# Optimization experiments

Measured on AMD Instinct MI355X. Metric: run time of the kernel, lower is better.

Reference implementation:

```python
import jax
import jax.numpy as jnp
from jax import lax
import numpy as np

D_MODEL = 2048
BATCH = 8
SEQ = 4096
DEPTH = 4
DEC_BATCH = 1
DEC_SEQ = 16384

HEAD_DIM = 128
LRU_WIDTH = 512
LRU_BLOCKS = 4
CONV_WIDTH = 4
CONV_LEFT = 2
LRU_C = 8.0
DIL_HEADS = 6
DIL_PATTERNS = ((128, 1), (512, 4), (2048, 16))
SWA_HEADS = 6
SWA_KV_HEADS = 2
SWA_WINDOW = 128
DIL_WIDTH = DIL_HEADS * HEAD_DIM
SWA_WIDTH = SWA_HEADS * HEAD_DIM
SWA_KV_WIDTH = SWA_KV_HEADS * HEAD_DIM
MIX_WIDTH = LRU_WIDTH + DIL_WIDTH + SWA_WIDTH
IN_SPLITS = tuple(int(c) for c in np.cumsum([LRU_WIDTH, LRU_WIDTH, DIL_WIDTH, DIL_WIDTH, DIL_WIDTH, SWA_WIDTH, SWA_KV_WIDTH]))
IN_WIDTH = IN_SPLITS[-1] + SWA_KV_WIDTH
GROUP_SPLITS = (LRU_WIDTH, LRU_WIDTH + DIL_WIDTH)
N_MEM = 256
MEM_HEADS = 4
MEM_WIDTH = MEM_HEADS * HEAD_DIM
D_FF = 4 * D_MODEL
EPS = 1e-6


def rms_norm(x, g):
    xf = x.astype(jnp.float32)
    y = xf * lax.rsqrt(jnp.mean(xf * xf, axis=-1, keepdims=True) + EPS)
    return (y * g.astype(jnp.float32)).astype(x.dtype)


def alibi_slopes(n):
    return jnp.asarray([2.0 ** (-8.0 * (i + 1) / n) for i in range(n)], dtype=jnp.float32)


def banded_attention(q, k, v, window, dist_scale, slopes):
    b, L, hq, dh = q.shape
    hkv = k.shape[2]
    rep = hq // hkv
    w = window
    nb = -(-L // w)
    lp = nb * w
    qb = jnp.pad(q, ((0, 0), (0, lp - L), (0, 0), (0, 0))).reshape(b, nb, w, hkv, rep, dh)
    pad_kv = ((0, 0), (w, lp - L + w), (0, 0), (0, 0))

    def key_blocks(t):
        tp = jnp.pad(t, pad_kv)
        return jnp.concatenate([tp[:, o * w:o * w + lp].reshape(b, nb, w, hkv, dh) for o in range(3)], axis=2)

    kb = key_blocks(k)
    vb = key_blocks(v)
    scores = jnp.einsum('bnqgrd,bnkgd->bngrqk', qb, kb, preferred_element_type=jnp.float32) * (dh ** -0.5)
    qi = jnp.arange(w)[:, None]
    kj = jnp.arange(3 * w)[None, :]
    rel = kj - w - qi
    k_pos = jnp.arange(nb)[:, None, None] * w + kj[None] - w
    valid = (jnp.abs(rel)[None] <= w) & (k_pos >= 0) & (k_pos < L)
    dist = (dist_scale * jnp.abs(rel)).astype(jnp.float32)
    bias = -slopes.reshape(hkv, rep)[:, :, None, None] * dist[None, None]
    logits = jnp.where(valid[None, :, None, None], scores + bias[None, None], -jnp.inf)
    m = jnp.max(logits, axis=-1)
    p = jnp.exp(logits - m[..., None])
    s = jnp.sum(p, axis=-1)
    o = jnp.einsum('bngrqk,bnkgd->bnqgrd', p.astype(v.dtype), vb, preferred_element_type=jnp.float32)
    o = o / s.transpose(0, 1, 4, 2, 3)[..., None]
    o = o.reshape(b, lp, hq, dh)[:, :L].astype(q.dtype)
    m = m.transpose(0, 1, 4, 2, 3).reshape(b, lp, hq)[:, :L]
    s = s.transpose(0, 1, 4, 2, 3).reshape(b, lp, hq)[:, :L]
    return o, m, s


def _linear_combine(c1, c2):
    a1, b1 = c1
    a2, b2 = c2
    return a1 * a2, a2 * b1 + b2


def rg_lru_mixer(xa, gate, conv_w, conv_b, wa, ba, wx, bx, lam):
    b, s, c = xa.shape
    xp = jnp.pad(xa, ((0, 0), (CONV_LEFT, CONV_WIDTH - 1 - CONV_LEFT), (0, 0)))
    xc = conv_b + sum(conv_w[j] * xp[:, j:j + s] for j in range(CONV_WIDTH))
    xc = xc.astype(jnp.float32)
    xblk = xc.reshape(b, s, LRU_BLOCKS, c // LRU_BLOCKS)
    h_total = jnp.zeros_like(xc)
    for direction in range(2):
        r = jax.nn.sigmoid(jnp.einsum('bsnd,nde->bsne', xblk, wa[direction]).reshape(b, s, c) + ba[direction])
        i = jax.nn.sigmoid(jnp.einsum('bsnd,nde->bsne', xblk, wx[direction]).reshape(b, s, c) + bx[direction])
        log_a = -LRU_C * r * jax.nn.softplus(-lam[direction].astype(jnp.float32))
        a = jnp.exp(log_a)
        u = jnp.sqrt(-jnp.expm1(2.0 * log_a)) * (i * xc)
        _, h = lax.associative_scan(_linear_combine, (a, u), axis=1, reverse=(direction == 1))
        h_total = h_total + h
    return (h_total * jax.nn.gelu(gate.astype(jnp.float32))).astype(xa.dtype)


def dilated_attention(q, k, v):
    b, s, nh, dh = q.shape
    slopes = alibi_slopes(nh)
    outs, ms, dens = [], [], []
    for window, d in DIL_PATTERNS:
        n = s // d

        def strided(t):
            return t.reshape(b, n, d, nh, dh).transpose(0, 2, 1, 3, 4).reshape(b * d, n, nh, dh)

        o, m, den = banded_attention(strided(q), strided(k), strided(v), window // (2 * d), d, slopes)
        outs.append(o.reshape(b, d, n, nh, dh).transpose(0, 2, 1, 3, 4).reshape(b, s, nh, dh))
        ms.append(m.reshape(b, d, n, nh).transpose(0, 2, 1, 3).reshape(b, s, nh))
        dens.append(den.reshape(b, d, n, nh).transpose(0, 2, 1, 3).reshape(b, s, nh))
    o = jnp.stack(outs).astype(jnp.float32)
    m = jnp.stack(ms)
    den = jnp.stack(dens)
    wgt = den * jnp.exp(m - jnp.max(m, axis=0))
    return (jnp.sum(wgt[..., None] * o, axis=0) / jnp.sum(wgt, axis=0)[..., None]).astype(q.dtype)


def windowed_gqa_sink(q, k, v, sink):
    o, m, den = banded_attention(q, k, v, SWA_WINDOW, 1, alibi_slopes(q.shape[2]))
    factor = jax.nn.sigmoid(m + jnp.log(den) - sink.astype(jnp.float32))
    return (o.astype(jnp.float32) * factor[..., None]).astype(q.dtype)


def parallel_mixer(h, w_in, conv_w, conv_b, lru_wa, lru_ba, lru_wx, lru_bx, lru_lam, swa_sink, group_norm, w_out):
    b, s, _ = h.shape
    proj = jnp.einsum('bsd,de->bse', h, w_in)
    xa, gate, qb, kb, vb, qc, kc, vc = jnp.split(proj, IN_SPLITS, axis=-1)
    ya = rg_lru_mixer(xa, gate, conv_w, conv_b, lru_wa, lru_ba, lru_wx, lru_bx, lru_lam)
    yb = dilated_attention(qb.reshape(b, s, DIL_HEADS, HEAD_DIM), kb.reshape(b, s, DIL_HEADS, HEAD_DIM),
                           vb.reshape(b, s, DIL_HEADS, HEAD_DIM)).reshape(b, s, DIL_WIDTH)
    yc = windowed_gqa_sink(qc.reshape(b, s, SWA_HEADS, HEAD_DIM), kc.reshape(b, s, SWA_KV_HEADS, HEAD_DIM),
                           vc.reshape(b, s, SWA_KV_HEADS, HEAD_DIM), swa_sink).reshape(b, s, SWA_WIDTH)
    g_a, g_b, g_c = jnp.split(group_norm, GROUP_SPLITS)
    y = jnp.concatenate([rms_norm(ya, g_a), rms_norm(yb, g_b), rms_norm(yc, g_c)], axis=-1)
    return jnp.einsum('bse,ed->bsd', y, w_out)


def memory_cross_attention(h, mem_n, w_mq, w_mk, w_mv, w_mo):
    b, s, _ = h.shape
    q = jnp.einsum('bsd,de->bse', h, w_mq).reshape(b, s, MEM_HEADS, HEAD_DIM)
    k = jnp.einsum('bmd,de->bme', mem_n, w_mk).reshape(b, -1, MEM_HEADS, HEAD_DIM)
    v = jnp.einsum('bmd,de->bme', mem_n, w_mv).reshape(b, -1, MEM_HEADS, HEAD_DIM)
    scores = jnp.einsum('bshd,bmhd->bhsm', q, k, preferred_element_type=jnp.float32) * (HEAD_DIM ** -0.5)
    p = jax.nn.softmax(scores, axis=-1)
    o = jnp.einsum('bhsm,bmhd->bshd', p.astype(v.dtype), v).reshape(b, s, MEM_WIDTH)
    return jnp.einsum('bse,ed->bsd', o, w_mo)


def squared_relu_mlp(h, w_ff1, w_ff2):
    u = jnp.square(jax.nn.relu(jnp.einsum('bsd,df->bsf', h, w_ff1)))
    return jnp.einsum('bsf,fd->bsd', u, w_ff2)


def trunk(x, mem, weights):
    (mix_norm_pre, mix_norm_post, w_in, conv_w, conv_b, lru_wa, lru_ba, lru_wx, lru_bx, lru_lam,
     swa_sink, group_norm, w_out, mem_norm_pre, mem_norm_post, mem_kv_norm, w_mq, w_mk, w_mv, w_mo,
     ffn_norm_pre, ffn_norm_post, w_ff1, w_ff2) = weights
    for l in range(DEPTH):
        y = parallel_mixer(rms_norm(x, mix_norm_pre[l]), w_in[l], conv_w[l], conv_b[l], lru_wa[l], lru_ba[l],
                           lru_wx[l], lru_bx[l], lru_lam[l], swa_sink[l], group_norm[l], w_out[l])
        x = x + rms_norm(y, mix_norm_post[l])
        y = memory_cross_attention(rms_norm(x, mem_norm_pre[l]), rms_norm(mem, mem_kv_norm[l]),
                                   w_mq[l], w_mk[l], w_mv[l], w_mo[l])
        x = x + rms_norm(y, mem_norm_post[l])
        y = squared_relu_mlp(rms_norm(x, ffn_norm_pre[l]), w_ff1[l], w_ff2[l])
        x = x + rms_norm(y, ffn_norm_post[l])
    return x


def setup_inputs(seed: int = 0) -> dict:
    key = jax.random.key(seed)
    ks = iter(jax.random.split(key, 40))

    def nrm(shape, fan_in):
        return jax.random.normal(next(ks), shape, jnp.float32) * (fan_in ** -0.5)

    def gain(shape):
        return 1.0 + 0.05 * jax.random.normal(next(ks), shape, jnp.float32)

    def small(shape, scale=0.01):
        return scale * jax.random.normal(next(ks), shape, jnp.float32)

    blk = LRU_WIDTH // LRU_BLOCKS
    x_prompt = jax.random.normal(next(ks), (BATCH, SEQ, D_MODEL), jnp.float32)
    x_sample = jax.random.normal(next(ks), (DEC_BATCH, DEC_SEQ, D_MODEL), jnp.float32)
    mem_prompt = jax.random.normal(next(ks), (BATCH, N_MEM, D_MODEL), jnp.float32)
    mem_sample = jax.random.normal(next(ks), (DEC_BATCH, N_MEM, D_MODEL), jnp.float32)
    a0 = jax.random.uniform(next(ks), (DEPTH, 2, LRU_WIDTH), jnp.float32, 0.9, 0.999)
    lru_lam = jnp.log(a0) - jnp.log1p(-a0)
    return {
        'x_prompt': x_prompt,
        'x_sample': x_sample,
        'mem_prompt': mem_prompt,
        'mem_sample': mem_sample,
        'mix_norm_pre': gain((DEPTH, D_MODEL)),
        'mix_norm_post': gain((DEPTH, D_MODEL)),
        'w_in': nrm((DEPTH, D_MODEL, IN_WIDTH), D_MODEL),
        'conv_w': nrm((DEPTH, CONV_WIDTH, LRU_WIDTH), CONV_WIDTH),
        'conv_b': small((DEPTH, LRU_WIDTH)),
        'lru_wa': nrm((DEPTH, 2, LRU_BLOCKS, blk, blk), blk),
        'lru_ba': small((DEPTH, 2, LRU_WIDTH)),
        'lru_wx': nrm((DEPTH, 2, LRU_BLOCKS, blk, blk), blk),
        'lru_bx': small((DEPTH, 2, LRU_WIDTH)),
        'lru_lam': lru_lam,
        'swa_sink': jax.random.normal(next(ks), (DEPTH, SWA_HEADS), jnp.float32),
# ... rest of the reference not shown
```

## Files before the change

kernel.hip:

```cpp
#include <hip/hip_runtime.h>
#include <cstdio>
#include <cstdint>
namespace pg8 {
#define PG8_LAS __attribute__((address_space(3)))
typedef unsigned short bf16_t;
typedef short bf16x8 __attribute__((ext_vector_type(8)));
typedef float f32x4 __attribute__((ext_vector_type(4)));
typedef unsigned u32x4 __attribute__((ext_vector_type(4)));
constexpr int BM = 256, BK = 64, HALF = 128, HTB = HALF * BK * 2  , STAGE_BYTES = 8 * HTB, NXCD = 8, WGM = 8;

__host__ __device__ __forceinline__ int lds_byte(int r, int c) { const int st = (r >> 4) * 2 + (c >> 5), rr = r & 15, cc = c & 31, ob = rr * 64 + cc * 2; return st * 1024 + (ob ^ (((ob >> 9) & 1) << 5)); }
__host__ __device__ __forceinline__ void stage_rc(int b, int& R, int& C) { const int st = b / 1024, sb = b % 1024, swz = sb ^ (((sb >> 9) & 1) << 5); R = (st >> 1) * 16 + swz / 64; C = (st & 1) * 32 + (swz % 64) / 2; }
__host__ __device__ __forceinline__ int perm32(int rho) { const int n = rho >> 4, i = rho & 15; return 8 * (i >> 2) + 4 * n + (i & 3); }

struct Unit { int pm, pn; };
struct Gemm { const bf16_t* A; const bf16_t* Bt; int M, N, K; };

struct StaticOrder {
    int nM, nN, nwg, G, c;
    __host__ __device__ void init(int M, int N, int G_, int c_) { nM = M / BM; nN = N / BM; nwg = nM * nN; G = G_; c = c_; }
    __host__ __device__ bool next(int i, Unit& u) const {
        const long L = (long)i * G + c; if (L >= nwg) return false;
        int wgid = (int)L; { const int q = nwg / NXCD, r = nwg % NXCD, xcd = wgid % NXCD, off = wgid / NXCD; wgid = (xcd < r ? xcd * (q + 1) : r * (q + 1) + (xcd - r) * q) + off; }
        const int nig = WGM * nN, gid = wgid / nig, fm = gid * WGM, gsz = (nM - fm) < WGM ? (nM - fm) : WGM;
        u.pm = fm + ((wgid % nig) % gsz); u.pn = (wgid % nig) / gsz; return true;
    }
    __device__ __forceinline__ void a_ready(const Unit&) const {}
    __device__ __forceinline__ void done(const Unit&) const {}
};

__device__ __forceinline__ unsigned cvt_pk_bf16(float lo, float hi) { unsigned r; asm volatile("v_cvt_pk_bf16_f32 %0, %1, %2" : "=v"(r) : "v"(lo), "v"(hi)); return r; }
template <int ACT  > struct EpiBf16 {
    static constexpr bool PERM = true, AFTER_DRAIN = false;
    bf16_t* O; int ldc; const float* bias; const float* rs;
    __device__ __forceinline__ void fused(f32x4 (&)[2][2][4][2], const Unit&, int, int, int, int, PG8_LAS unsigned char*, int, int) const {}
    __device__ __forceinline__ void operator()(const f32x4 (&acc)[2][2][4][2], const Unit& u, int wr, int wc, int fr, int fq) const {
        const int row0 = u.pm * BM + wr * 64 + fr; const int colt = u.pn * BM; bf16_t* base = O;
        const int col0 = colt + wc * 32 + 8 * fq;
        f32x4 bv[2][2];
#pragma unroll
        for (int bj = 0; bj < 2; ++bj)
#pragma unroll
            for (int n = 0; n < 2; ++n) bv[bj][n] = bias ? *(const f32x4*)(bias + col0 + bj * HALF + 4 * n) : (f32x4){0.f, 0.f, 0.f, 0.f};
#pragma unroll
        for (int ai = 0; ai < 2; ++ai)
#pragma unroll
            for (int m = 0; m < 4; ++m) { bf16_t* rowp = base + (size_t)(row0 + ai * HALF + m * 16) * ldc + col0; const float sc = rs ? rs[row0 + ai * HALF + m * 16] : 1.f;
#pragma unroll
                for (int bj = 0; bj < 2; ++bj) { f32x4 v0 = (acc[ai][bj][m][0] + bv[bj][0]) * sc, v1 = (acc[ai][bj][m][1] + bv[bj][1]) * sc;
                    if (ACT == 1) {
#pragma unroll
                        for (int j = 0; j < 4; ++j) { const float a = fmaxf(v0[j], 0.f), b = fmaxf(v1[j], 0.f); v0[j] = a * a; v1[j] = b * b; } }
                    u32x4 w; w.x = cvt_pk_bf16(v0[0], v0[1]); w.y = cvt_pk_bf16(v0[2], v0[3]); w.z = cvt_pk_bf16(v1[0], v1[1]); w.w = cvt_pk_bf16(v1[2], v1[3]);
                    *(u32x4*)(rowp + bj * HALF) = w; } }
    }
};

template <class Epi, class Sched, bool ALIGN_EPI = false, bool SP2 = false>
__device__ __forceinline__ void gemm_phase(PG8_LAS unsigned char* lds, const Gemm g, const Sched& S, const Epi& E, const int tid_in) {
    int tid_ = tid_in; asm volatile("" : "+v"(tid_));
    const int tid = tid_, wid = __builtin_amdgcn_readfirstlane(tid >> 6), lane = tid & 63, wr = wid >> 2, wc = wid & 3, fr = lane & 15, fq = lane >> 4;
    const int K = g.K, nt = K / BK;
    unsigned voffA[2], voffB[2];
#pragma unroll
    for (int i = 0; i < 2; ++i) { int R, C; stage_rc(tid * 16 + i * 8192, R, C); const int Rb = Epi::PERM ? ((R & ~31) + perm32(R & 31)) : R;
        voffA[i] = (unsigned)(R * K + C) * 2u; voffB[i] = (unsigned)(Rb * K + C) * 2u; }
    const size_t kstep = (size_t)(BK * 2);
    const size_t hstep = (size_t)HALF * K * 2;
    const size_t tstep = 2 * hstep;
    const unsigned ldsw = (unsigned)wid * 1024u;
    const int aoff = lds_byte(wr * 64 + fr, fq * 8), boff = lds_byte(wc * 32 + fr, fq * 8);
#define PG8_SA(b, h) (((b) * 2 + (h)) * HTB)
#define PG8_SB(b, h) ((4 + (b) * 2 + (h)) * HTB)
#define PG8_STAGE(bufoff, gbase, voff) do { _Pragma("unroll") for (int _i = 0; _i < 2; ++_i) \
        __builtin_amdgcn_global_load_lds((const unsigned*)((const char*)(gbase) + (voff)[_i]), (PG8_LAS unsigned*)(lds + (bufoff) + ldsw + _i * 8192), 16, 0, 0); } while (0)
#define PG8_LDA(dst, b, h) do { _Pragma("unroll") for (int m = 0; m < 4; ++m) _Pragma("unroll") for (int k = 0; k < 2; ++k) dst[m][k] = *(const PG8_LAS bf16x8*)(lds + PG8_SA(b, h) + aoff + m * 2048 + k * 1024); } while (0)
#define PG8_LDB(dst, b, h) do { _Pragma("unroll") for (int n = 0; n < 2; ++n) _Pragma("unroll") for (int k = 0; k < 2; ++k) dst[n][k] = *(const PG8_LAS bf16x8*)(lds + PG8_SB(b, h) + boff + n * 2048 + k * 1024); } while (0)
#define PG8_MMA(ai, bj, At, Bt) do { __builtin_amdgcn_s_setprio(1); _Pragma("unroll") for (int m = 0; m < 4; ++m) _Pragma("unroll") for (int n = 0; n < 2; ++n) _Pragma("unroll") for (int k = 0; k < 2; ++k) \
        acc[ai][bj][m][n] = __builtin_amdgcn_mfma_f32_16x16x32_bf16(Bt[n][k], At[m][k], acc[ai][bj][m][n], 0, 0, 0); __builtin_amdgcn_s_setprio(0); } while (0)
#define PG8_WAIT_V(n) asm volatile("s_waitcnt vmcnt(" #n ")" ::: "memory")
#define PG8_WAIT_L(n) asm volatile("s_waitcnt lgkmcnt(" #n ")" ::: "memory")
#define PG8_BAR __builtin_amdgcn_s_barrier()
#define PG8_SCHED __builtin_amdgcn_sched_barrier(0)
    Unit cur, nxt; int ui = 0;
    if (!S.next(0, cur)) return;
    f32x4 acc[2][2][4][2];
#pragma unroll
    for (int a = 0; a < 2; ++a)
#pragma unroll
        for (int b = 0; b < 2; ++b)
#pragma unroll
            for (int m = 0; m < 4; ++m)
#pragma unroll
                for (int n = 0; n < 2; ++n) acc[a][b][m][n] = (f32x4){0.f, 0.f, 0.f, 0.f};
    bf16x8 At[4][2], B0[2][2], B1[2][2];
    const char* cA = (const char*)g.A + (size_t)cur.pm * tstep; const char* cB = (const char*)g.Bt + (size_t)cur.pn * tstep;
    S.a_ready(cur);
    if constexpr (SP2) {
        PG8_STAGE(PG8_SB(0, 0), cB, voffB); PG8_STAGE(PG8_SB(0, 1), cB + hstep, voffB); PG8_STAGE(PG8_SA(0, 0), cA, voffA); PG8_STAGE(PG8_SA(0, 1), cA + hstep, voffA);
        if (wr == 1) PG8_BAR;
        PG8_WAIT_V(2); PG8_BAR;
        PG8_STAGE(PG8_SB(1, 0), cB + kstep, voffB); PG8_STAGE(PG8_SA(1, 0), cA + kstep, voffA); PG8_STAGE(PG8_SB(1, 1), cB + hstep + kstep, voffB);
        PG8_WAIT_V(6); PG8_BAR;
    } else {
        PG8_STAGE(PG8_SB(0, 0), cB, voffB); PG8_STAGE(PG8_SA(0, 0), cA, voffA); PG8_STAGE(PG8_SB(0, 1), cB + hstep, voffB); PG8_STAGE(PG8_SA(0, 1), cA + hstep, voffA);
        if (wr == 1) PG8_BAR;
        PG8_WAIT_V(4); PG8_BAR;
        PG8_STAGE(PG8_SB(1, 0), cB + kstep, voffB); PG8_STAGE(PG8_SA(1, 0), cA + kstep, voffA); PG8_STAGE(PG8_SB(1, 1), cB + hstep + kstep, voffB);
        PG8_WAIT_V(6); PG8_BAR;
    }
    for (;;) {
        const bool has_next = S.next(ui + 1, nxt);
        const char* nA = has_next ? (const char*)g.A + (size_t)nxt.pm * tstep : cA; const char* nB = has_next ? (const char*)g.Bt + (size_t)nxt.pn * tstep : cB;
        for (int t = 0; t < nt; t += 2) {
            const bool last = (t == nt - 2);
            const char* a1 = cA + (size_t)(t + 1) * kstep;
            const char* a2 = last ? nA : cA + (size_t)(t + 2) * kstep; const char* b2 = last ? nB : cB + (size_t)(t + 2) * kstep;
            const char* a3 = a2 + kstep; const char* b3 = b2 + kstep;
            if (last && has_next) S.a_ready(nxt);
            if constexpr (SP2) {
            PG8_LDB(B0, 0, 0); PG8_LDB(B1, 0, 1); PG8_SCHED; PG8_LDA(At, 0, 0); PG8_STAGE(PG8_SA(1, 1), a1 + hstep, voffA);
            PG8_WAIT_V(8); PG8_WAIT_L(0); PG8_BAR; PG8_MMA(0, 0, At, B0); PG8_MMA(0, 1, At, B1); PG8_BAR; PG8_SCHED;
            PG8_LDA(At, 0, 1); PG8_STAGE(PG8_SB(0, 0), b2, voffB); PG8_STAGE(PG8_SB(0, 1), b2 + hstep, voffB); PG8_STAGE(PG8_SA(0, 0), a2, voffA);
            PG8_WAIT_V(8); PG8_WAIT_L(0); PG8_BAR; PG8_MMA(1, 0, At, B0); PG8_MMA(1, 1, At, B1); PG8_BAR; PG8_SCHED;
            PG8_LDB(B0, 1, 0); PG8_LDB(B1, 1, 1); PG8_SCHED; PG8_LDA(At, 1, 0); PG8_STAGE(PG8_SA(0, 1), a2 + hstep, voffA);
            PG8_WAIT_V(8); PG8_WAIT_L(0); PG8_BAR; PG8_MMA(0, 0, At, B0); PG8_MMA(0, 1, At, B1); PG8_BAR; PG8_SCHED;
            PG8_LDA(At, 1, 1); PG8_STAGE(PG8_SB(1, 0), b3, voffB); PG8_STAGE(PG8_SB(1, 1), b3 + hstep, voffB); PG8_STAGE(PG8_SA(1, 0), a3, voffA);
            PG8_WAIT_V(8); PG8_WAIT_L(0); PG8_BAR; PG8_MMA(1, 0, At, B0); PG8_MMA(1, 1, At, B1); PG8_BAR; PG8_SCHED;
            } else {
            PG8_LDB(B0, 0, 0); PG8_SCHED; PG8_LDA(At, 0, 0); PG8_STAGE(PG8_SA(1, 1), a1 + hstep, voffA);
            PG8_WAIT_L(8); PG8_BAR; PG8_WAIT_L(0); PG8_MMA(0, 0, At, B0); PG8_BAR; PG8_SCHED;
            PG8_LDB(B1, 0, 1); PG8_STAGE(PG8_SB(0, 0), b2, voffB);
            PG8_BAR; PG8_WAIT_L(0); PG8_MMA(0, 1, At, B1); PG8_BAR;
            PG8_LDA(At, 0, 1); PG8_STAGE(PG8_SA(0, 0), a2, voffA);
            PG8_BAR; PG8_WAIT_L(0); PG8_MMA(1, 0, At, B0); PG8_BAR; PG8_SCHED;
            PG8_STAGE(PG8_SB(0, 1), b2 + hstep, voffB);
            PG8_WAIT_V(6); PG8_BAR; PG8_MMA(1, 1, At, B1); PG8_BAR;
            PG8_LDB(B0, 1, 0); PG8_SCHED; PG8_LDA(At, 1, 0); PG8_STAGE(PG8_SA(0, 1), a2 + hstep, voffA);
            PG8_WAIT_L(8); PG8_BAR; PG8_WAIT_L(0); PG8_MMA(0, 0, At, B0); PG8_BAR; PG8_SCHED;
            PG8_LDB(B1, 1, 1); PG8_STAGE(PG8_SB(1, 0), b3, voffB);
            PG8_BAR; PG8_WAIT_L(0); PG8_MMA(0, 1, At, B1); PG8_BAR;
            PG8_LDA(At, 1, 1); PG8_STAGE(PG8_SA(1, 0), a3, voffA);
            PG8_BAR; PG8_WAIT_L(0); PG8_MMA(1, 0, At, B0); PG8_BAR; PG8_SCHED;
            PG8_STAGE(PG8_SB(1, 1), b3 + hstep, voffB);
            PG8_WAIT_V(6); PG8_BAR; PG8_MMA(1, 1, At, B1); PG8_BAR;
            }
        }
        if constexpr (ALIGN_EPI) { if (wr == 0) PG8_BAR; }
        if constexpr (!Epi::AFTER_DRAIN) { E(acc, cur, wr, wc, fr, fq); S.done(cur); }
        if (!has_next) break;
#pragma unroll
        for (int a = 0; a < 2; ++a)
#pragma unroll
            for (int b = 0; b < 2; ++b)
#pragma unroll
                for (int m = 0; m < 4; ++m)
#pragma unroll
                    for (int n = 0; n < 2; ++n) acc[a][b][m][n] = (f32x4){0.f, 0.f, 0.f, 0.f};
        cur = nxt; cA = nA; cB = nB; ++ui;
        if constexpr (ALIGN_EPI) { if (wr == 1) PG8_BAR; }
    }
    PG8_WAIT_V(0);
    if constexpr (!ALIGN_EPI) { if (wr == 0) PG8_BAR; }
    PG8_BAR;
    if constexpr (Epi::AFTER_DRAIN) { E.fused(acc, cur, wr, wc, fr, fq, lds, wid, lane); S.done(cur); }
#undef PG8_SA
#undef PG8_SB
#undef PG8_STAGE
#undef PG8_LDA
#undef PG8_LDB
#undef PG8_MMA
#undef PG8_WAIT_V
#undef PG8_WAIT_L
#undef PG8_BAR
#undef PG8_SCHED
}
}

constexpr int NWAVES = 8;
#ifndef MK_PER_PHASE
#define MK_PER_PHASE 0
#endif
constexpr int D = 2048, DEPTH = 4, SEQ_P = 4096, NB_P = 8, SEQ_S = 16384;
constexpr int MP = NB_P * SEQ_P;
constexpr int M = MP + SEQ_S;
constexpr int HD = 128, LRU_W = 512, IN_W = 4608;
constexpr int C_XA = 0, C_GATE = 512, C_QB = 1024, C_KB = 1792, C_VB = 2560, C_QC = 3328, C_KC = 4096, C_VC = 4352;
constexpr int PA_W = 1024, NHB = 28;
constexpr int NMEM = 256, MEM_W = 512, NSEQ = 9, MMEM = NSEQ * NMEM;
constexpr int DFF = 8192, FCH = 8192, NFCH = 6;
constexpr float EPS = 1e-6f;
constexpr int LCH = 32, NCHK = M / LCH;
enum { P_CONV = 0, P_PROJ, P_XC, P_GATES, P_AGG, P_CARRY, P_LRU, P_ATT, P_COMB, P_WOUT, P_ROW1, P_MQ, P_XATT, P_MO, P_ROW2, P_FF0, P_FF1, P_ROW3 = P_FF0 + 2 * 6, NP };
constexpr int NPHASES = NP * DEPTH;

constexpr size_t MiB = 1u << 20;
constexpr size_t WS_CTL = 0, CTL_ZERO_BYTES = 1 * MiB;
constexpr size_t WS_WIN = 2 * MiB, WS_WOUT = 20 * MiB, WS_WMQ = 28 * MiB, WS_WMKV = 30 * MiB, WS_WMO = 34 * MiB, WS_WG = 36 * MiB, WS_W1 = 38 * MiB, WS_W2 = 70 * MiB;
constexpr size_t WS_MEMN = 102 * MiB, WS_MEMKV = 111 * MiB, WS_AGG = 116 * MiB, WS_GBIAS = 122 * MiB;
constexpr size_t WS_XH = 124 * MiB, WS_XL = 316 * MiB, WS_YBUF = 508 * MiB, WS_PROJ = 700 * MiB, WS_AGG2 = 1132 * MiB, WS_CAR = 1148 * MiB, WS_RSTD = 1156 * MiB, WS_END = 1157 * MiB;
constexpr size_t OUT_XC = 0, OUT_YMIX = 48 * MiB;
static_assert(OUT_YMIX + (size_t)M * D * 2 <= (size_t)M * D * 4, "d_out scratch map");
constexpr size_t WS_U = WS_PROJ, WS_Q = WS_PROJ + 256 * MiB, WS_O = WS_PROJ + 304 * MiB;
static_assert(WS_PROJ + (size_t)M * IN_W * 2 <= WS_AGG2 && WS_O + (size_t)M * MEM_W * 2 <= WS_AGG2 && WS_U + (size_t)FCH * DFF * 2 <= WS_AGG2, "ws map");
constexpr int CW_BAR = 4096;

constexpr int RING_OFF = 0, RING_BYTES = 131072;
constexpr int LDSCTL_OFF = 8 * 16640, MISC_OFF = LDSCTL_OFF + 320;
constexpr int LDS_BYTES = 147456;

#define GAS __attribute__((address_space(1)))
#define LAS __attribute__((address_space(3)))
typedef unsigned short bf16;
typedef unsigned v4u __attribute__((ext_vector_type(4)));
typedef unsigned v2u __attribute__((ext_vector_type(2)));
typedef float f32x4 __attribute__((ext_vector_type(4)));
typedef GAS unsigned gu32;
typedef unsigned u32x4_t __attribute__((ext_vector_type(4)));
#define RLX_AGENT __ATOMIC_RELAXED, __HIP_MEMORY_SCOPE_AGENT
#define LDS_WAIT() asm volatile("s_waitcnt lgkmcnt(0)" ::: "memory")
#define VM_WAIT() asm volatile("s_waitcnt vmcnt(0)" ::: "memory")
__device__ __forceinline__ unsigned f2bf(float f) { unsigned u = __builtin_bit_cast(unsigned, f); return (u + 0x7fffu + ((u >> 16) & 1u)) >> 16; }
__device__ __forceinline__ unsigned pk2(float lo, float hi) { return f2bf(lo) | (f2bf(hi) << 16); }
typedef float f32x2_t __attribute__((ext_vector_type(2)));
typedef __bf16 bf16x2_t __attribute__((ext_vector_type(2)));
__device__ __forceinline__ unsigned cvtpk_s(float lo, float hi) { f32x2_t v = {lo, hi}; bf16x2_t b = __builtin_convertvector(v, bf16x2_t); return __builtin_bit_cast(unsigned, b); }
__device__ __forceinline__ float bflo(unsigned u) { return __uint_as_float(u << 16); }
// ... 378 lines not shown
            f32x4 y[8]; float ss = 0.f;
#pragma unroll
            for (int j = 0; j < 8; ++j) { y[j] = (f32x4){bflo(ya[j].x), bfhi(ya[j].x), bflo(ya[j].y), bfhi(ya[j].y)}; ss += (y[j].x * y[j].x + y[j].y * y[j].y) + (y[j].z * y[j].z + y[j].w * y[j].w); }
            const float rstd = rsqrtf(wave_sum_fast(ss) * (1.f / D) + EPS);
#pragma unroll
            for (int j = 0; j < 8; ++j) { const f32x4 xh = (f32x4){bflo(ha[j].x), bfhi(ha[j].x), bflo(ha[j].y), bfhi(ha[j].y)};
                x[j] = xh * inva + y[j] * rstd * gp[j]; }
        }
        if (MODE == 2) {
#pragma unroll
            for (int j = 0; j < 8; ++j) __builtin_nontemporal_store(x[j], (f32x4*)(OUT + (size_t)m * D + 256 * j + 4 * lane));
        } else {
#pragma unroll
            for (int j = 0; j < 8; ++j) s2 += (x[j].x * x[j].x + x[j].y * x[j].y) + (x[j].z * x[j].z + x[j].w * x[j].w);
            const float ms = wave_sum_fast(s2) * (1.f / D) + EPS, r2 = rsqrtf(ms), inv = 1.f / r2;
#pragma unroll
            for (int j = 0; j < 8; ++j) { const f32x4 xs = x[j] * r2;
                v2u h; h.x = cvtpk_s(xs.x, xs.y); h.y = cvtpk_s(xs.z, xs.w);
                *(v2u*)(XH + (size_t)m * D + 256 * j + 4 * lane) = h; }
            if (lane == 0) RSTD[m] = inv;
        }
#pragma unroll
        for (int j = 0; j < 8; ++j) { fa[j] = fb[j]; ha[j] = hb[j]; ya[j] = yb[j]; fb[j] = fc[j]; hb[j] = hc[j]; yb[j] = yc[j]; }
        inva = invb; invb = invc;
    }
#undef ROWS_LOAD
}

struct Args { const float* in[28]; float* out; unsigned char* ws; int ph_lo, ph_hi, mask, sync; };
static_assert(sizeof(Args) == 28 * 8 + 8 + 8 + 16, "Args has no padding");

__global__ void __launch_bounds__(NWAVES * 64, 2) trunk_fwd(Args args) {
    extern __shared__ __attribute__((aligned(16))) unsigned char lds[];
    LAS unsigned char* L = (LAS unsigned char*)lds;
    volatile LAS unsigned* MISC = (volatile LAS unsigned*)(L + MISC_OFF);
    const int tid0 = threadIdx.x;
    const int G0 = gridDim.x, bid0 = blockIdx.x, wave0 = __builtin_amdgcn_readfirstlane(tid0 >> 6);
    { gu32* ctl0 = (gu32*)(args.ws + WS_CTL); (void)ctl0; }
    for (int u = tid0; u < (LDS_BYTES - LDSCTL_OFF) / 4; u += NWAVES * 64) ((LAS unsigned*)(L + LDSCTL_OFF))[u] = 0u;
    __syncthreads();
    XcdBarrier bar; bar.bar = (unsigned*)((gu32*)(args.ws + WS_CTL) + CW_BAR); bar.x = 0; bar.st = nullptr;
    if (args.sync) bar = xcd_barrier_post((unsigned*)((gu32*)(args.ws + WS_CTL) + CW_BAR), MISC + 8);
    const int lo = args.ph_lo, hi = args.ph_hi;
    const int pmask = args.mask, psync = args.sync;
#define IN(k) (((pmask >> ((k) % NP)) & 1) && lo <= (k) && (k) < hi)
#define SEAM(k) do { if (psync && lo <= (k) && (k) + 1 < hi) xcd_barrier(bar); } while (0)

#pragma unroll 1
    for (int l = 0; l < DEPTH; ++l) {
        const int pb = l * NP;
        unsigned char* ws = args.ws; float* X = args.out;
        asm volatile("" : "+s"(ws), "+s"(X));
#define PHASE_IDS() unsigned ones_ = ~0u; int wave = wave0, G = G0, bid = bid0; asm volatile("" : "+s"(ones_), "+s"(wave), "+s"(G), "+s"(bid)); const int lane = (int)__builtin_amdgcn_mbcnt_hi(ones_, __builtin_amdgcn_mbcnt_lo(ones_, 0u)); const int tid = wave * 64 + lane; const int gw = bid * NWAVES + wave, NGW = G * NWAVES; (void)lane; (void)gw; (void)NGW; (void)tid
        const float* x_prompt = args.in[0]; const float* x_sample = args.in[1]; const float* mem_prompt = args.in[2]; const float* mem_sample = args.in[3];
        bf16* WIN_T = (bf16*)(ws + WS_WIN); bf16* WOUT_T = (bf16*)(ws + WS_WOUT); bf16* WMQ_T = (bf16*)(ws + WS_WMQ); bf16* WMKV_T = (bf16*)(ws + WS_WMKV);
        bf16* WMO_T = (bf16*)(ws + WS_WMO); bf16* WG_T = (bf16*)(ws + WS_WG); bf16* W1_T = (bf16*)(ws + WS_W1); bf16* W2_T = (bf16*)(ws + WS_W2);
        bf16* MEMN = (bf16*)(ws + WS_MEMN); bf16* MEMKV = (bf16*)(ws + WS_MEMKV); float* AGG = (float*)(ws + WS_AGG2); float* BAGG = (float*)(ws + WS_CAR); float* BC = (float*)(ws + WS_CAR + 5 * MiB); float* GBIAS = (float*)(ws + WS_GBIAS);
        bf16* XC = (bf16*)((unsigned char*)X + OUT_XC); bf16* XH = (bf16*)(ws + WS_XH); float* RSTD = (float*)(ws + WS_RSTD); bf16* YBUF = (bf16*)(ws + WS_YBUF); bf16* PA = (bf16*)(ws + WS_PROJ); bf16* HB = PA + (size_t)M * PA_W;
        bf16* UBUF = (bf16*)(ws + WS_U); bf16* QBUF = (bf16*)(ws + WS_Q); bf16* OBUF = (bf16*)(ws + WS_O);
        bf16* GATES = YBUF;
        bf16* YMIX = (bf16*)((unsigned char*)X + OUT_YMIX);
        if (IN(pb + P_CONV)) { PHASE_IDS();
            LAS float* scr = (LAS float*)(L + RING_OFF + wave * 16384);
            const float* w_in = args.in[6] + (size_t)l * D * IN_W; const float* w_out = args.in[16] + (size_t)l * D * D;
            const float* w_mq = args.in[20] + (size_t)l * D * MEM_W; const float* w_mk = args.in[21] + (size_t)l * D * MEM_W; const float* w_mv = args.in[22] + (size_t)l * D * MEM_W;
            const float* w_mo = args.in[23] + (size_t)l * MEM_W * D; const float* w_ff1 = args.in[26] + (size_t)l * D * DFF; const float* w_ff2 = args.in[27] + (size_t)l * DFF * D;
            constexpr int I_IN = (D / 64) * (IN_W / 64), I_OUT = (D / 64) * (D / 64), I_MQ = (D / 64) * (MEM_W / 64), I_MO = (MEM_W / 64) * (D / 64), I_1 = (D / 64) * (DFF / 64), I_2 = (DFF / 64) * (D / 64);
            constexpr int NITEMS = I_IN + I_OUT + 3 * I_MQ + I_MO + I_1 + I_2;
#define TDECODE(t, it_) do { int r_ = (it_); \
                if (r_ < I_IN) { t.W = w_in; t.WT = WIN_T; t.K = D; t.N = IN_W; t.row_off = 0; t.gk = args.in[4] + (size_t)l * D; } \
                else if ((r_ -= I_IN) < I_OUT) { t.W = w_out; t.WT = WOUT_T; t.K = D; t.N = D; t.row_off = 0; t.gk = nullptr; } \
                else if ((r_ -= I_OUT) < I_MQ) { t.W = w_mq; t.WT = WMQ_T; t.K = D; t.N = MEM_W; t.row_off = 0; t.gk = args.in[17] + (size_t)l * D; } \
                else if ((r_ -= I_MQ) < I_MQ) { t.W = w_mk; t.WT = WMKV_T; t.K = D; t.N = MEM_W; t.row_off = 0; t.gk = nullptr; } \
                else if ((r_ -= I_MQ) < I_MQ) { t.W = w_mv; t.WT = WMKV_T; t.K = D; t.N = MEM_W; t.row_off = MEM_W; t.gk = nullptr; } \
                else if ((r_ -= I_MQ) < I_MO) { t.W = w_mo; t.WT = WMO_T; t.K = MEM_W; t.N = D; t.row_off = 0; t.gk = nullptr; } \
                else if ((r_ -= I_MO) < I_1) { t.W = w_ff1; t.WT = W1_T; t.K = D; t.N = DFF; t.row_off = 0; t.gk = args.in[24] + (size_t)l * D; } \
                else { r_ -= I_1; t.W = w_ff2; t.WT = W2_T; t.K = DFF; t.N = D; t.row_off = 0; t.gk = nullptr; } \
                const int nblk_ = t.N / 64; t.k0 = 64 * (r_ / nblk_); t.n0 = 64 * (r_ % nblk_); } while (0)
            {
                LAS float* scr64 = (LAS float*)(L + wave * 16640);
                for (int it = gw; it < NITEMS; it += NGW) { TItem ta; f32x4 va[16]; TDECODE(ta, it); titem_load(ta, lane, va); titem_store(ta, lane, va, scr64); }
            }
#undef TDECODE
            for (int i = bid * 512 + tid; i < 2048 * 64; i += G * 512) {
                const int row = i >> 6, kc = i & 63, k0 = kc * 8, gi = row & 3, cch = row >> 2, n = cch >> 7, e = cch & 127;
                v4u o = (v4u){0u, 0u, 0u, 0u};
                if ((k0 >> 7) == n) {
                    const float* wsrc = ((gi & 1) ? args.in[11] : args.in[9]) + ((size_t)((l * 2 + (gi >> 1)) * 4 + n)) * 16384 + (size_t)(k0 & 127) * 128 + e;
                    o.x = pk2(wsrc[0], wsrc[128]); o.y = pk2(wsrc[256], wsrc[384]); o.z = pk2(wsrc[512], wsrc[640]); o.w = pk2(wsrc[768], wsrc[896]);
                }
                *(v4u*)(WG_T + (size_t)row * 512 + k0) = o;
            }
            for (int i = bid * 512 + tid; i < 2048; i += G * 512) { const int gi = i & 3, c = i >> 2;
                GBIAS[i] = ((gi & 1) ? args.in[12] : args.in[10])[(size_t)(l * 2 + (gi >> 1)) * 512 + c]; }
            for (int r = gw; r < MMEM; r += NGW) {
                const float* src = r < NB_P * NMEM ? mem_prompt + (size_t)r * D : mem_sample + (size_t)(r - NB_P * NMEM) * D;
                row_pass(src, nullptr, nullptr, nullptr, args.in[19] + (size_t)l * D, MEMN + (size_t)r * D, lane);
            }
            if (l == 0) rows_split<0>(x_prompt, x_sample, XH, nullptr, nullptr, RSTD, nullptr, gw, NGW, lane);
        }
        SEAM(pb + P_CONV);
        if (IN(pb + P_PROJ)) { PHASE_IDS();
            { pg8::Gemm g{XH, WIN_T, M, IN_W, D}; pg8::StaticOrder S; S.init(M, IN_W, G, bid); EpiProj E{PA, HB};
              pg8::gemm_phase<EpiProj, pg8::StaticOrder, true, true>(L + RING_OFF, g, S, E, tid); }
            { pg8::Gemm g{MEMN, WMKV_T, MMEM, 2 * MEM_W, D}; pg8::StaticOrder S; S.init(MMEM, 2 * MEM_W, G, (bid + 128) % G); pg8::EpiBf16<0> E{MEMKV, 2 * MEM_W, nullptr};
              pg8::gemm_phase<pg8::EpiBf16<0>, pg8::StaticOrder, true, true>(L + RING_OFF, g, S, E, tid); }
        }
        SEAM(pb + P_PROJ);
        if (IN(pb + P_XC)) { PHASE_IDS();
            const float* cw = args.in[7] + (size_t)l * 4 * LRU_W; const float* cb = args.in[8] + (size_t)l * LRU_W;
            for (int i = bid * 512 + tid; i < (M / 4) * 64; i += G * 512) {
                const int m0 = (i >> 6) * 4, c0 = (i & 63) * 8; const int s0 = seq_start_row(m0), s1 = seq_end_row(m0);
                v4u w[7];
#pragma unroll
                for (int j = 0; j < 7; ++j) { const int r = m0 + j - 2; w[j] = (r >= s0 && r < s1) ? *(const v4u*)(PA + (size_t)r * PA_W + C_XA + c0) : (v4u){0u, 0u, 0u, 0u}; }
                float cwv[4][8], cbv[8];
#pragma unroll
                for (int j = 0; j < 4; ++j) { const f32x4 a = *(const f32x4*)(cw + j * LRU_W + c0), b = *(const f32x4*)(cw + j * LRU_W + c0 + 4);
                    cwv[j][0] = a.x; cwv[j][1] = a.y; cwv[j][2] = a.z; cwv[j][3] = a.w; cwv[j][4] = b.x; cwv[j][5] = b.y; cwv[j][6] = b.z; cwv[j][7] = b.w; }
                { const f32x4 a = *(const f32x4*)(cb + c0), b = *(const f32x4*)(cb + c0 + 4); cbv[0] = a.x; cbv[1] = a.y; cbv[2] = a.z; cbv[3] = a.w; cbv[4] = b.x; cbv[5] = b.y; cbv[6] = b.z; cbv[7] = b.w; }
#pragma unroll
                for (int q = 0; q < 4; ++q) {
                    float acc[8];
#pragma unroll
                    for (int e = 0; e < 8; ++e) acc[e] = cbv[e];
#pragma unroll
                    for (int j = 0; j < 4; ++j) { const v4u ww = w[q + j];
                        acc[0] += cwv[j][0] * bflo(ww.x); acc[1] += cwv[j][1] * bfhi(ww.x); acc[2] += cwv[j][2] * bflo(ww.y); acc[3] += cwv[j][3] * bfhi(ww.y);
                        acc[4] += cwv[j][4] * bflo(ww.z); acc[5] += cwv[j][5] * bfhi(ww.z); acc[6] += cwv[j][6] * bflo(ww.w); acc[7] += cwv[j][7] * bfhi(ww.w); }
                    v4u o; o.x = cvtpk_s(acc[0], acc[1]); o.y = cvtpk_s(acc[2], acc[3]); o.z = cvtpk_s(acc[4], acc[5]); o.w = cvtpk_s(acc[6], acc[7]);
                    *(v4u*)(XC + (size_t)(m0 + q) * LRU_W + c0) = o;
                }
            }
        }
        SEAM(pb + P_XC);
        if (IN(pb + P_GATES)) { PHASE_IDS();
            pg8::Gemm g{XC, WG_T, M, 2048, LRU_W}; pg8::StaticOrder S; S.init(M, 2048, G, bid); EpiLU E{GATES, XC, GBIAS, args.in[13] + (size_t)l * 2 * 512};
            pg8::gemm_phase<EpiLU, pg8::StaticOrder, true, true>(L + RING_OFF, g, S, E, tid);
        }
        SEAM(pb + P_GATES);
        if (IN(pb + P_AGG)) { PHASE_IDS();
            LAS float* SA = (LAS float*)(L + RING_OFF);
            for (int wu = bid; wu < (M / 256) * 4; wu += G) {
                const int bk = wu >> 2, ci = bk * 8 + wave, c0 = (wu & 3) * 128 + 2 * lane;
                float Af[2] = {1.f, 1.f}, Hf[2] = {0.f, 0.f}, Pb[2] = {1.f, 1.f}, Hb[2] = {0.f, 0.f};
                const bf16* lp = GATES + ((size_t)ci * LCH * LRU_W + c0) * 4;
#pragma unroll
                for (int hh = 0; hh < 2; ++hh) {
                    v4u w[16];
#pragma unroll
                    for (int t = 0; t < 16; ++t) w[t] = *(const v4u*)(lp + (size_t)(hh * 16 + t) * (LRU_W * 4));
#pragma unroll
                    for (int t = 0; t < 16; ++t) {
                        float a;
                        a = __builtin_amdgcn_exp2f(bflo(w[t].x)); Hf[0] = a * Hf[0] + bfhi(w[t].x); Af[0] *= a;
                        a = __builtin_amdgcn_exp2f(bflo(w[t].z)); Hf[1] = a * Hf[1] + bfhi(w[t].z); Af[1] *= a;
                        a = __builtin_amdgcn_exp2f(bflo(w[t].y)); Hb[0] += Pb[0] * bfhi(w[t].y); Pb[0] *= a;
                        a = __builtin_amdgcn_exp2f(bflo(w[t].w)); Hb[1] += Pb[1] * bfhi(w[t].w); Pb[1] *= a;
                    }
                }
                { LAS f32x4* s4 = (LAS f32x4*)(SA + (wave * 64 + lane) * 8); s4[0] = (f32x4){Af[0], Hf[0], Af[1], Hf[1]}; s4[1] = (f32x4){Pb[0], Hb[0], Pb[1], Hb[1]}; }
                __syncthreads();
                float Alf[2] = {1.f, 1.f}, Hlf[2] = {0.f, 0.f}, Alb[2] = {1.f, 1.f}, Hlb[2] = {0.f, 0.f};
                for (int j = 0; j < wave; ++j) { const f32x4 v = *(const LAS f32x4*)(SA + (j * 64 + lane) * 8);
                    Hlf[0] = v.x * Hlf[0] + v.y; Alf[0] *= v.x; Hlf[1] = v.z * Hlf[1] + v.w; Alf[1] *= v.z; }
                for (int j = 7; j > wave; --j) { const f32x4 v = *(const LAS f32x4*)(SA + (j * 64 + lane) * 8 + 4);
                    Hlb[0] = v.x * Hlb[0] + v.y; Alb[0] *= v.x; Hlb[1] = v.z * Hlb[1] + v.w; Alb[1] *= v.z; }
                *(f32x4*)(AGG + ((size_t)(ci * 2 + 0) * 512 + c0) * 2) = (f32x4){Alf[0], Hlf[0], Alf[1], Hlf[1]};
                *(f32x4*)(AGG + ((size_t)(ci * 2 + 1) * 512 + c0) * 2) = (f32x4){Alb[0], Hlb[0], Alb[1], Hlb[1]};
                const int sq = bk < 128 ? (bk >> 4) : 8, bis = bk < 128 ? (bk & 15) : bk - 128;
                if (wave == 7) {
#pragma unroll
                    for (int e = 0; e < 2; ++e) *(float2*)(BAGG + (((size_t)(sq * 2 + 0) * 512 + c0 + e) * 64 + bis) * 2) = make_float2(Af[e] * Alf[e], Af[e] * Hlf[e] + Hf[e]);
                }
                if (wave == 0) {
#pragma unroll
                    for (int e = 0; e < 2; ++e) *(float2*)(BAGG + (((size_t)(sq * 2 + 1) * 512 + c0 + e) * 64 + bis) * 2) = make_float2(Pb[e] * Alb[e], Pb[e] * Hlb[e] + Hb[e]);
                }
                __syncthreads();
            }
        }
        SEAM(pb + P_AGG);
        if (IN(pb + P_CARRY)) { PHASE_IDS();
            for (int id = gw; id < NSEQ * 2 * 512; id += NGW) {
                const int dr = (id >> 9) & 1, s = id >> 10, nb = s < NB_P ? SEQ_P / 256 : SEQ_S / 256;
                const int blk = dr ? nb - 1 - lane : lane; const bool ok = lane < nb;
                float A = 1.f, H = 0.f;
                if (ok) { const float2 ah = *(const float2*)(BAGG + ((size_t)id * 64 + blk) * 2); A = ah.x; H = ah.y; }
#pragma unroll
                for (int off = 1; off < 64; off <<= 1) { const int src = ((lane - off) & 63) << 2;
                    const float Ap = __builtin_bit_cast(float, __builtin_amdgcn_ds_bpermute(src, __builtin_bit_cast(int, A))), Hp = __builtin_bit_cast(float, __builtin_amdgcn_ds_bpermute(src, __builtin_bit_cast(int, H)));
                    if (lane >= off) { H = A * Hp + H; A = A * Ap; } }
                const float cin = __builtin_bit_cast(float, __builtin_amdgcn_ds_bpermute(((lane - 1) & 63) << 2, __builtin_bit_cast(int, H)));
                if (ok) BC[(size_t)id * 64 + blk] = lane == 0 ? 0.f : cin;
            }
        }
        SEAM(pb + P_CARRY);
        if (IN(pb + P_LRU)) { PHASE_IDS();
            for (int u = gw; u < NCHK * 4; u += NGW) {
                const int ci = u >> 2, c0 = (u & 3) * 128 + 2 * lane;
                const int bk = ci >> 3, sq = bk < 128 ? (bk >> 4) : 8, bis = bk < 128 ? (bk & 15) : bk - 128;
                const f32x4 lf = *(const f32x4*)(AGG + ((size_t)(ci * 2 + 0) * 512 + c0) * 2), lb = *(const f32x4*)(AGG + ((size_t)(ci * 2 + 1) * 512 + c0) * 2);
                float hf0 = lf.x * BC[((size_t)(sq * 2 + 0) * 512 + c0) * 64 + bis] + lf.y, hf1 = lf.z * BC[((size_t)(sq * 2 + 0) * 512 + c0 + 1) * 64 + bis] + lf.w;
                float hb0 = lb.x * BC[((size_t)(sq * 2 + 1) * 512 + c0) * 64 + bis] + lb.y, hb1 = lb.z * BC[((size_t)(sq * 2 + 1) * 512 + c0 + 1) * 64 + bis] + lb.w;
                const bf16* lp = GATES + ((size_t)ci * LCH * LRU_W + c0) * 4;
                const bf16* pp = PA + (size_t)ci * LCH * PA_W + C_GATE + c0; bf16* yp = YMIX + (size_t)ci * LCH * D + c0;
                float hv0[LCH], hv1[LCH]; v4u w[LCH]; unsigned gt[LCH];
#pragma unroll
                for (int hh = 0; hh < 2; ++hh) {
#pragma unroll
                  for (int t = 0; t < 16; ++t) { const int tt = hh * 16 + t; w[tt] = __builtin_nontemporal_load((const v4u*)(lp + (size_t)tt * (LRU_W * 4))); gt[tt] = *(const unsigned*)(pp + (size_t)tt * PA_W); }
#pragma unroll
                  for (int t = 0; t < 16; ++t) { const int tt = hh * 16 + t; float a;
                    a = __builtin_amdgcn_exp2f(bflo(w[tt].x)); hf0 = a * hf0 + bfhi(w[tt].x); hv0[tt] = hf0;
                    a = __builtin_amdgcn_exp2f(bflo(w[tt].z)); hf1 = a * hf1 + bfhi(w[tt].z); hv1[tt] = hf1; } }
#pragma unroll
                for (int tt = LCH - 1; tt >= 0; --tt) { float a;
                    a = __builtin_amdgcn_exp2f(bflo(w[tt].y)); hb0 = a * hb0 + bfhi(w[tt].y);
                    a = __builtin_amdgcn_exp2f(bflo(w[tt].w)); hb1 = a * hb1 + bfhi(w[tt].w);
                    *(unsigned*)(yp + (size_t)tt * D) = pk2((hv0[tt] + hb0) * fgelu(bflo(gt[tt])), (hv1[tt] + hb1) * fgelu(bfhi(gt[tt]))); }
            }
// ... 143 lines not shown
```

Measured before the change: 20.11 ms.

## Exploit block-diagonal LRU gate weights to shrink gate GEMM K from 512 to 128

The gate GEMM previously multiplied against a dense 2048x512 weight matrix that was zero outside the block-diagonal (one 128-wide block per LRU block). The GEMM gains a KS template parameter so each N tile reads only its own 128-column slice of A and a compact 2048x128 weight matrix. The weight-packing loop writes only the nonzero blocks. This removes three quarters of the MFMA work and weight traffic in the gate phase, at the cost of a shorter K loop with less pipelining depth per tile.

```diff
diff --git a/kernel.hip b/kernel.hip
--- a/kernel.hip
+++ b/kernel.hip
@@ -56,18 +56,19 @@
     }
 };
 
-template <class Epi, class Sched, bool ALIGN_EPI = false, bool SP2 = false>
+template <class Epi, class Sched, bool ALIGN_EPI = false, bool SP2 = false, int KS = 0>
 __device__ __forceinline__ void gemm_phase(PG8_LAS unsigned char* lds, const Gemm g, const Sched& S, const Epi& E, const int tid_in) {
     int tid_ = tid_in; asm volatile("" : "+v"(tid_));
     const int tid = tid_, wid = __builtin_amdgcn_readfirstlane(tid >> 6), lane = tid & 63, wr = wid >> 2, wc = wid & 3, fr = lane & 15, fq = lane >> 4;
-    const int K = g.K, nt = K / BK;
+    const int K = g.K, KB = KS ? KS : K; int nt = KB / BK; if (KS) asm volatile("" : "+s"(nt));
     unsigned voffA[2], voffB[2];
 #pragma unroll
     for (int i = 0; i < 2; ++i) { int R, C; stage_rc(tid * 16 + i * 8192, R, C); const int Rb = Epi::PERM ? ((R & ~31) + perm32(R & 31)) : R;
-        voffA[i] = (unsigned)(R * K + C) * 2u; voffB[i] = (unsigned)(Rb * K + C) * 2u; }
+        voffA[i] = (unsigned)(R * K + C) * 2u; voffB[i] = (unsigned)(Rb * KB + C) * 2u; }
     const size_t kstep = (size_t)(BK * 2);
     const size_t hstep = (size_t)HALF * K * 2;
     const size_t tstep = 2 * hstep;
+    const size_t hstepB = (size_t)HALF * KB * 2, tstepB = 2 * hstepB;
     const unsigned ldsw = (unsigned)wid * 1024u;
     const int aoff = lds_byte(wr * 64 + fr, fq * 8), boff = lds_byte(wc * 32 + fr, fq * 8);
 #define PG8_SA(b, h) (((b) * 2 + (h)) * HTB)
@@ -94,24 +95,24 @@
 #pragma unroll
                 for (int n = 0; n < 2; ++n) acc[a][b][m][n] = (f32x4){0.f, 0.f, 0.f, 0.f};
     bf16x8 At[4][2], B0[2][2], B1[2][2];
-    const char* cA = (const char*)g.A + (size_t)cur.pm * tstep; const char* cB = (const char*)g.Bt + (size_t)cur.pn * tstep;
+    const char* cA = (const char*)g.A + (size_t)cur.pm * tstep + (KS ? (size_t)(cur.pn >> 1) * (KS * 2) : 0); const char* cB = (const char*)g.Bt + (size_t)cur.pn * tstepB;
     S.a_ready(cur);
     if constexpr (SP2) {
-        PG8_STAGE(PG8_SB(0, 0), cB, voffB); PG8_STAGE(PG8_SB(0, 1), cB + hstep, voffB); PG8_STAGE(PG8_SA(0, 0), cA, voffA); PG8_STAGE(PG8_SA(0, 1), cA + hstep, voffA);
+        PG8_STAGE(PG8_SB(0, 0), cB, voffB); PG8_STAGE(PG8_SB(0, 1), cB + hstepB, voffB); PG8_STAGE(PG8_SA(0, 0), cA, voffA); PG8_STAGE(PG8_SA(0, 1), cA + hstep, voffA);
         if (wr == 1) PG8_BAR;
         PG8_WAIT_V(2); PG8_BAR;
-        PG8_STAGE(PG8_SB(1, 0), cB + kstep, voffB); PG8_STAGE(PG8_SA(1, 0), cA + kstep, voffA); PG8_STAGE(PG8_SB(1, 1), cB + hstep + kstep, voffB);
+        PG8_STAGE(PG8_SB(1, 0), cB + kstep, voffB); PG8_STAGE(PG8_SA(1, 0), cA + kstep, voffA); PG8_STAGE(PG8_SB(1, 1), cB + hstepB + kstep, voffB);
         PG8_WAIT_V(6); PG8_BAR;
     } else {
-        PG8_STAGE(PG8_SB(0, 0), cB, voffB); PG8_STAGE(PG8_SA(0, 0), cA, voffA); PG8_STAGE(PG8_SB(0, 1), cB + hstep, voffB); PG8_STAGE(PG8_SA(0, 1), cA + hstep, voffA);
+        PG8_STAGE(PG8_SB(0, 0), cB, voffB); PG8_STAGE(PG8_SA(0, 0), cA, voffA); PG8_STAGE(PG8_SB(0, 1), cB + hstepB, voffB); PG8_STAGE(PG8_SA(0, 1), cA + hstep, voffA);
         if (wr == 1) PG8_BAR;
         PG8_WAIT_V(4); PG8_BAR;
-        PG8_STAGE(PG8_SB(1, 0), cB + kstep, voffB); PG8_STAGE(PG8_SA(1, 0), cA + kstep, voffA); PG8_STAGE(PG8_SB(1, 1), cB + hstep + kstep, voffB);
+        PG8_STAGE(PG8_SB(1, 0), cB + kstep, voffB); PG8_STAGE(PG8_SA(1, 0), cA + kstep, voffA); PG8_STAGE(PG8_SB(1, 1), cB + hstepB + kstep, voffB);
         PG8_WAIT_V(6); PG8_BAR;
     }
     for (;;) {
         const bool has_next = S.next(ui + 1, nxt);
-        const char* nA = has_next ? (const char*)g.A + (size_t)nxt.pm * tstep : cA; const char* nB = has_next ? (const char*)g.Bt + (size_t)nxt.pn * tstep : cB;
+        const char* nA = has_next ? (const char*)g.A + (size_t)nxt.pm * tstep + (KS ? (size_t)(nxt.pn >> 1) * (KS * 2) : 0) : cA; const char* nB = has_next ? (const char*)g.Bt + (size_t)nxt.pn * tstepB : cB;
         for (int t = 0; t < nt; t += 2) {
             const bool last = (t == nt - 2);
             const char* a1 = cA + (size_t)(t + 1) * kstep;
@@ -121,11 +122,11 @@
             if constexpr (SP2) {
             PG8_LDB(B0, 0, 0); PG8_LDB(B1, 0, 1); PG8_SCHED; PG8_LDA(At, 0, 0); PG8_STAGE(PG8_SA(1, 1), a1 + hstep, voffA);
             PG8_WAIT_V(8); PG8_WAIT_L(0); PG8_BAR; PG8_MMA(0, 0, At, B0); PG8_MMA(0, 1, At, B1); PG8_BAR; PG8_SCHED;
-            PG8_LDA(At, 0, 1); PG8_STAGE(PG8_SB(0, 0), b2, voffB); PG8_STAGE(PG8_SB(0, 1), b2 + hstep, voffB); PG8_STAGE(PG8_SA(0, 0), a2, voffA);
+            PG8_LDA(At, 0, 1); PG8_STAGE(PG8_SB(0, 0), b2, voffB); PG8_STAGE(PG8_SB(0, 1), b2 + hstepB, voffB); PG8_STAGE(PG8_SA(0, 0), a2, voffA);
             PG8_WAIT_V(8); PG8_WAIT_L(0); PG8_BAR; PG8_MMA(1, 0, At, B0); PG8_MMA(1, 1, At, B1); PG8_BAR; PG8_SCHED;
             PG8_LDB(B0, 1, 0); PG8_LDB(B1, 1, 1); PG8_SCHED; PG8_LDA(At, 1, 0); PG8_STAGE(PG8_SA(0, 1), a2 + hstep, voffA);
             PG8_WAIT_V(8); PG8_WAIT_L(0); PG8_BAR; PG8_MMA(0, 0, At, B0); PG8_MMA(0, 1, At, B1); PG8_BAR; PG8_SCHED;
-            PG8_LDA(At, 1, 1); PG8_STAGE(PG8_SB(1, 0), b3, voffB); PG8_STAGE(PG8_SB(1, 1), b3 + hstep, voffB); PG8_STAGE(PG8_SA(1, 0), a3, voffA);
+            PG8_LDA(At, 1, 1); PG8_STAGE(PG8_SB(1, 0), b3, voffB); PG8_STAGE(PG8_SB(1, 1), b3 + hstepB, voffB); PG8_STAGE(PG8_SA(1, 0), a3, voffA);
             PG8_WAIT_V(8); PG8_WAIT_L(0); PG8_BAR; PG8_MMA(1, 0, At, B0); PG8_MMA(1, 1, At, B1); PG8_BAR; PG8_SCHED;
             } else {
             PG8_LDB(B0, 0, 0); PG8_SCHED; PG8_LDA(At, 0, 0); PG8_STAGE(PG8_SA(1, 1), a1 + hstep, voffA);
@@ -134,7 +135,7 @@
             PG8_BAR; PG8_WAIT_L(0); PG8_MMA(0, 1, At, B1); PG8_BAR;
             PG8_LDA(At, 0, 1); PG8_STAGE(PG8_SA(0, 0), a2, voffA);
             PG8_BAR; PG8_WAIT_L(0); PG8_MMA(1, 0, At, B0); PG8_BAR; PG8_SCHED;
-            PG8_STAGE(PG8_SB(0, 1), b2 + hstep, voffB);
+            PG8_STAGE(PG8_SB(0, 1), b2 + hstepB, voffB);
             PG8_WAIT_V(6); PG8_BAR; PG8_MMA(1, 1, At, B1); PG8_BAR;
             PG8_LDB(B0, 1, 0); PG8_SCHED; PG8_LDA(At, 1, 0); PG8_STAGE(PG8_SA(0, 1), a2 + hstep, voffA);
             PG8_WAIT_L(8); PG8_BAR; PG8_WAIT_L(0); PG8_MMA(0, 0, At, B0); PG8_BAR; PG8_SCHED;
@@ -142,7 +143,7 @@
             PG8_BAR; PG8_WAIT_L(0); PG8_MMA(0, 1, At, B1); PG8_BAR;
             PG8_LDA(At, 1, 1); PG8_STAGE(PG8_SA(1, 0), a3, voffA);
             PG8_BAR; PG8_WAIT_L(0); PG8_MMA(1, 0, At, B0); PG8_BAR; PG8_SCHED;
-            PG8_STAGE(PG8_SB(1, 1), b3 + hstep, voffB);
+            PG8_STAGE(PG8_SB(1, 1), b3 + hstepB, voffB);
             PG8_WAIT_V(6); PG8_BAR; PG8_MMA(1, 1, At, B1); PG8_BAR;
             }
         }
@@ -687,14 +688,11 @@
                 for (int it = gw; it < NITEMS; it += NGW) { TItem ta; f32x4 va[16]; TDECODE(ta, it); titem_load(ta, lane, va); titem_store(ta, lane, va, scr64); }
             }
 #undef TDECODE
-            for (int i = bid * 512 + tid; i < 2048 * 64; i += G * 512) {
-                const int row = i >> 6, kc = i & 63, k0 = kc * 8, gi = row & 3, cch = row >> 2, n = cch >> 7, e = cch & 127;
-                v4u o = (v4u){0u, 0u, 0u, 0u};
-                if ((k0 >> 7) == n) {
-                    const float* wsrc = ((gi & 1) ? args.in[11] : args.in[9]) + ((size_t)((l * 2 + (gi >> 1)) * 4 + n)) * 16384 + (size_t)(k0 & 127) * 128 + e;
-                    o.x = pk2(wsrc[0], wsrc[128]); o.y = pk2(wsrc[256], wsrc[384]); o.z = pk2(wsrc[512], wsrc[640]); o.w = pk2(wsrc[768], wsrc[896]);
-                }
-                *(v4u*)(WG_T + (size_t)row * 512 + k0) = o;
+            for (int i = bid * 512 + tid; i < 2048 * 16; i += G * 512) {
+                const int row = i >> 4, k0 = (i & 15) * 8, gi = row & 3, cch = row >> 2, n = cch >> 7, e = cch & 127;
+                const float* wsrc = ((gi & 1) ? args.in[11] : args.in[9]) + ((size_t)((l * 2 + (gi >> 1)) * 4 + n)) * 16384 + (size_t)k0 * 128 + e;
+                v4u o; o.x = pk2(wsrc[0], wsrc[128]); o.y = pk2(wsrc[256], wsrc[384]); o.z = pk2(wsrc[512], wsrc[640]); o.w = pk2(wsrc[768], wsrc[896]);
+                *(v4u*)(WG_T + (size_t)row * 128 + k0) = o;
             }
             for (int i = bid * 512 + tid; i < 2048; i += G * 512) { const int gi = i & 3, c = i >> 2;
                 GBIAS[i] = ((gi & 1) ? args.in[12] : args.in[10])[(size_t)(l * 2 + (gi >> 1)) * 512 + c]; }
@@ -741,7 +739,7 @@
         SEAM(pb + P_XC);
         if (IN(pb + P_GATES)) { PHASE_IDS();
             pg8::Gemm g{XC, WG_T, M, 2048, LRU_W}; pg8::StaticOrder S; S.init(M, 2048, G, bid); EpiLU E{GATES, XC, GBIAS, args.in[13] + (size_t)l * 2 * 512};
-            pg8::gemm_phase<EpiLU, pg8::StaticOrder, true, true>(L + RING_OFF, g, S, E, tid);
+            pg8::gemm_phase<EpiLU, pg8::StaticOrder, true, true, 128>(L + RING_OFF, g, S, E, tid);
         }
         SEAM(pb + P_GATES);
         if (IN(pb + P_AGG)) { PHASE_IDS();
```

Measured after the change: 19.89 ms. About the same (-1.1%).
